# Kernel tuning notes

Hardware: AMD Instinct MI355X
Metric: run time of the kernel (lower is better)

The kernel has to match this reference:

```python
"""One inference step of a 2-layer hybrid decoder trunk (RetNet retention / Hawk RG-LRU interleaved,
macaron half-step SwiGLU FFNs, DeepNorm post-LayerNorm), run for a prompt group and a sample group
that share all weights.

Inputs:
  x_prompt   (BATCH, SEQ, D_MODEL)        new sequences, positions 0..SEQ-1
  x_sample   (DEC_BATCH, DEC_SEQ, D_MODEL) new tokens at positions PAST_LEN..PAST_LEN+DEC_SEQ-1
  state_ret  (N_RET_LAYERS, DEC_BATCH, RET_HEADS, RET_DK, RET_DV)  retention recurrent state
  state_conv (N_REC_LAYERS, DEC_BATCH, CONV_W-1, D_RNN)            last conv-input rows
  state_lru  (N_REC_LAYERS, DEC_BATCH, D_RNN)                      RG-LRU hidden state
  weights (see setup_inputs)
Output tuple:
  (y_prompt (BATCH, SEQ, D_MODEL),
   y_sample (DEC_BATCH, DEC_SEQ, D_MODEL),
   new_ret_prompt  (N_RET_LAYERS, BATCH, RET_HEADS, RET_DK, RET_DV),
   new_conv_prompt (N_REC_LAYERS, BATCH, CONV_W-1, D_RNN),
   new_lru_prompt  (N_REC_LAYERS, BATCH, D_RNN),
   new_ret_sample  (N_RET_LAYERS, DEC_BATCH, RET_HEADS, RET_DK, RET_DV),
   new_conv_sample (N_REC_LAYERS, DEC_BATCH, CONV_W-1, D_RNN),
   new_lru_sample  (N_REC_LAYERS, DEC_BATCH, D_RNN))
"""
import math
import jax, jax.numpy as jnp
from jax import lax

D_MODEL = 1024
BATCH = 8
SEQ = 2048
DEPTH = 2
DEC_BATCH = 128
DEC_SEQ = 4
PAST_LEN = 16384

N_MIXERS = 2
N_RET_LAYERS = (DEPTH + 1) // 2
N_REC_LAYERS = DEPTH // 2
RET_HEADS = 4
RET_DK = D_MODEL // RET_HEADS
RET_DV = 2 * D_MODEL // RET_HEADS
RET_QK = RET_HEADS * RET_DK
RET_VDIM = RET_HEADS * RET_DV
RET_CHUNK = 128
ROPE_BASE = 10000.0
D_RNN = 1280
LRU_BLOCKS = 8
LRU_BS = D_RNN // LRU_BLOCKS
CONV_W = 4
LRU_C = 8.0
D_FF = 2816
ALPHA = (2.0 * DEPTH) ** 0.25
BETA = (8.0 * DEPTH) ** -0.25
LN_EPS = 1e-5
GN_EPS = 1e-6


def layer_norm(x, g, b):
    xf = x.astype(jnp.float32)
    mu = jnp.mean(xf, -1, keepdims=True)
    var = jnp.mean(jnp.square(xf - mu), -1, keepdims=True)
    return ((xf - mu) * lax.rsqrt(var + LN_EPS) * g + b).astype(x.dtype)


def swiglu(x, w_in, w_out):
    g, u = jnp.split(x @ w_in, 2, axis=-1)
    return (jax.nn.silu(g) * u) @ w_out


def rotary(x, pos):
    half = x.shape[-1] // 2
    inv = ROPE_BASE ** (-jnp.arange(half, dtype=jnp.float32) / half)
    ang = pos.astype(jnp.float32)[:, None] * inv[None, :]
    cos, sin = jnp.cos(ang), jnp.sin(ang)
    x1, x2 = x[..., :half], x[..., half:]
    return jnp.concatenate([x1 * cos - x2 * sin, x1 * sin + x2 * cos], axis=-1)


def retention_log_gamma():
    return jnp.log1p(-jnp.exp2(-5.0 - jnp.arange(RET_HEADS, dtype=jnp.float32)))


def retention_chunkwise(q, k, v, s0):
    B, H, T, dk = q.shape
    dv = v.shape[-1]
    C = math.gcd(T, RET_CHUNK)
    n = T // C
    lg = retention_log_gamma()
    idx = jnp.arange(C, dtype=jnp.float32)
    rel = idx[:, None] - idx[None, :]
    dmask = jnp.where(rel >= 0, jnp.exp(lg[:, None, None] * jnp.maximum(rel, 0.0)), 0.0)
    q_dec = jnp.exp(lg[:, None] * (idx + 1.0))[:, :, None]
    k_dec = jnp.exp(lg[:, None] * (C - 1.0 - idx))[:, :, None]
    chunk_dec = jnp.exp(lg * C)[:, None, None]

    def to_chunks(a):
        return a.reshape(B, H, n, C, a.shape[-1]).transpose(2, 0, 1, 3, 4)

    def step(s, qkv):
        qc, kc, vc = qkv
        scores = jnp.einsum('bhcd,bhed->bhce', qc, kc) * dmask
        o = (jnp.einsum('bhce,bhev->bhcv', scores, vc)
             + jnp.einsum('bhcd,bhdv->bhcv', qc * q_dec, s))
        s = s * chunk_dec + jnp.einsum('bhcd,bhcv->bhdv', kc * k_dec, vc)
        return s, o

    s, o = lax.scan(step, s0, (to_chunks(q), to_chunks(k), to_chunks(v)))
    o = o.transpose(1, 2, 0, 3, 4).reshape(B, H, T, dv)
    return o, s


def retention_mixer(x, pos, s0, w_in, gn_g, w_out):
    B, T, _ = x.shape
    proj = x @ w_in
    q, k, v, g = jnp.split(proj, [RET_QK, 2 * RET_QK, 2 * RET_QK + RET_VDIM], axis=-1)

    def heads(a, d):
        return a.reshape(B, T, RET_HEADS, d).transpose(0, 2, 1, 3).astype(jnp.float32)

    q = rotary(heads(q, RET_DK), pos)
    k = rotary(heads(k, RET_DK), pos) * (RET_DK ** -0.5)
    v = heads(v, RET_DV)
    o, s = retention_chunkwise(q, k, v, s0.astype(jnp.float32))
    mu = jnp.mean(o, -1, keepdims=True)
    var = jnp.mean(jnp.square(o - mu), -1, keepdims=True)
    o = ((o - mu) * lax.rsqrt(var + GN_EPS)).transpose(0, 2, 1, 3).reshape(B, T, RET_VDIM) * gn_g
    y = (jax.nn.silu(g.astype(jnp.float32)) * o).astype(x.dtype) @ w_out
    return y, s


def rglru_mixer(x, conv_buf, h0, w_in, conv_w, conv_b, w_a, b_a, w_i, b_i, lam, w_out):
    B, T, _ = x.shape
    gate_br, xb = jnp.split(x @ w_in, 2, axis=-1)
    gate_br = jax.nn.gelu(gate_br, approximate=True)
    xp = jnp.concatenate([conv_buf.astype(xb.dtype), xb], axis=1)
    xc = conv_b + sum(conv_w[j] * xp[:, j:j + T] for j in range(CONV_W))
    new_buf = xp[:, T:]
    xcb = xc.reshape(B, T, LRU_BLOCKS, LRU_BS)
    r = jax.nn.sigmoid(jnp.einsum('btni,nij->btnj', xcb, w_a).reshape(B, T, D_RNN) + b_a)
    i = jax.nn.sigmoid(jnp.einsum('btni,nij->btnj', xcb, w_i).reshape(B, T, D_RNN) + b_i)
    log_a = -LRU_C * r.astype(jnp.float32) * jax.nn.softplus(-lam.astype(jnp.float32))
    a = jnp.exp(log_a)
    u = jnp.sqrt(-jnp.expm1(2.0 * log_a)) * (i * xc).astype(jnp.float32)

    def step(h, au):
        a_t, u_t = au
        h = a_t * h + u_t
        return h, h

    h_last, hs = lax.scan(step, h0.astype(jnp.float32), (a.transpose(1, 0, 2), u.transpose(1, 0, 2)))
    hs = hs.transpose(1, 0, 2).astype(x.dtype)
    y = (gate_br * hs) @ w_out
    return y, new_buf, h_last


def trunk(x, pos, ret_states, conv_states, lru_states, ln_g, ln_b, ffn1_w_in, ffn1_w_out,
          ffn2_w_in, ffn2_w_out, ret_w_in, ret_gn_g, ret_w_out, rec_w_in, rec_conv_w, rec_conv_b,
          rec_w_a, rec_b_a, rec_w_i, rec_b_i, rec_lam, rec_w_out):
    new_ret, new_conv, new_lru = [], [], []
    for layer in range(DEPTH):
        j = layer // N_MIXERS
        x = layer_norm(ALPHA * x + 0.5 * swiglu(x, ffn1_w_in[layer], ffn1_w_out[layer]),
                       ln_g[layer, 0], ln_b[layer, 0])
        if layer % N_MIXERS == 0:
            m, s = retention_mixer(x, pos, ret_states[j], ret_w_in[j], ret_gn_g[j], ret_w_out[j])
            new_ret.append(s)
        else:
            m, cb, h = rglru_mixer(x, conv_states[j], lru_states[j], rec_w_in[j], rec_conv_w[j],
                                   rec_conv_b[j], rec_w_a[j], rec_b_a[j], rec_w_i[j], rec_b_i[j],
                                   rec_lam[j], rec_w_out[j])
            new_conv.append(cb)
            new_lru.append(h)
        x = layer_norm(ALPHA * x + m, ln_g[layer, 1], ln_b[layer, 1])
        x = layer_norm(ALPHA * x + 0.5 * swiglu(x, ffn2_w_in[layer], ffn2_w_out[layer]),
                       ln_g[layer, 2], ln_b[layer, 2])
    return x, jnp.stack(new_ret), jnp.stack(new_conv), jnp.stack(new_lru)


def setup_inputs(seed: int = 0) -> dict:
    key = jax.random.key(seed)
    ks = jax.random.split(key, 32)
    f32 = jnp.float32
    nrm = lambda k, shape, s: jax.random.normal(k, shape, f32) * s
    u = jax.random.uniform(ks[24], (N_REC_LAYERS, D_RNN), f32, 0.9, 0.999)
    a0 = u ** (1.0 / LRU_C)
    return {
        'x_prompt': nrm(ks[0], (BATCH, SEQ, D_MODEL), 1.0),
        'x_sample': nrm(ks[1], (DEC_BATCH, DEC_SEQ, D_MODEL), 1.0),
        'state_ret': nrm(ks[2], (N_RET_LAYERS, DEC_BATCH, RET_HEADS, RET_DK, RET_DV), 0.5),
        'state_conv': nrm(ks[3], (N_REC_LAYERS, DEC_BATCH, CONV_W - 1, D_RNN), 1.0),
        'state_lru': nrm(ks[4], (N_REC_LAYERS, DEC_BATCH, D_RNN), 0.5),
        'ln_g': 1.0 + nrm(ks[5], (DEPTH, 3, D_MODEL), 0.02),
        'ln_b': nrm(ks[6], (DEPTH, 3, D_MODEL), 0.02),
        'ffn1_w_in': nrm(ks[7], (DEPTH, D_MODEL, 2 * D_FF), D_MODEL ** -0.5),
        'ffn1_w_out': nrm(ks[8], (DEPTH, D_FF, D_MODEL), BETA * D_FF ** -0.5),
        'ffn2_w_in': nrm(ks[9], (DEPTH, D_MODEL, 2 * D_FF), D_MODEL ** -0.5),
        'ffn2_w_out': nrm(ks[10], (DEPTH, D_FF, D_MODEL), BETA * D_FF ** -0.5),
        'ret_w_in': nrm(ks[11], (N_RET_LAYERS, D_MODEL, 2 * RET_QK + 2 * RET_VDIM), D_MODEL ** -0.5),
        'ret_gn_g': 1.0 + nrm(ks[12], (N_RET_LAYERS, RET_VDIM), 0.02),
        'ret_w_out': nrm(ks[13], (N_RET_LAYERS, RET_VDIM, D_MODEL), BETA * RET_VDIM ** -0.5),
        'rec_w_in': nrm(ks[14], (N_REC_LAYERS, D_MODEL, 2 * D_RNN), D_MODEL ** -0.5),
        'rec_conv_w': nrm(ks[15], (N_REC_LAYERS, CONV_W, D_RNN), CONV_W ** -0.5),
        'rec_conv_b': nrm(ks[16], (N_REC_LAYERS, D_RNN), 0.02),
        'rec_w_a': nrm(ks[17], (N_REC_LAYERS, LRU_BLOCKS, LRU_BS, LRU_BS), LRU_BS ** -0.5),
        'rec_b_a': nrm(ks[18], (N_REC_LAYERS, D_RNN), 0.02),
        'rec_w_i': nrm(ks[19], (N_REC_LAYERS, LRU_BLOCKS, LRU_BS, LRU_BS), LRU_BS ** -0.5),
        'rec_b_i': nrm(ks[20], (N_REC_LAYERS, D_RNN), 0.02),
        'rec_lam': jnp.log(a0) - jnp.log1p(-a0),
        'rec_w_out': nrm(ks[21], (N_REC_LAYERS, D_RNN, D_MODEL), BETA * D_RNN ** -0.5),
    }


def reference(x_prompt, x_sample, state_ret, state_conv, state_lru, ln_g, ln_b, ffn1_w_in,
              ffn1_w_out, ffn2_w_in, ffn2_w_out, ret_w_in, ret_gn_g, ret_w_out, rec_w_in,
              rec_conv_w, rec_conv_b, rec_w_a, rec_b_a, rec_w_i, rec_b_i, rec_lam, rec_w_out):
    weights = (ln_g, ln_b, ffn1_w_in, ffn1_w_out, ffn2_w_in, ffn2_w_out, ret_w_in, ret_gn_g,
               ret_w_out, rec_w_in, rec_conv_w, rec_conv_b, rec_w_a, rec_b_a, rec_w_i, rec_b_i,
               rec_lam, rec_w_out)
    bp, tp, _ = x_prompt.shape
    ts = x_sample.shape[1]
    zero_ret = jnp.zeros((N_RET_LAYERS, bp, RET_HEADS, RET_DK, RET_DV), jnp.float32)
    zero_conv = jnp.zeros((N_REC_LAYERS, bp, CONV_W - 1, D_RNN), x_prompt.dtype)
    zero_lru = jnp.zeros((N_REC_LAYERS, bp, D_RNN), jnp.float32)
    pos_prompt = jnp.arange(tp, dtype=jnp.int32)
    y_prompt, ret_p, conv_p, lru_p = trunk(x_prompt, pos_prompt, zero_ret, zero_conv, zero_lru, *weights)
    pos_sample = PAST_LEN + jnp.arange(ts, dtype=jnp.int32)
    y_sample, ret_s, conv_s, lru_s = trunk(x_sample, pos_sample, state_ret, state_conv, state_lru, *weights)
    return (y_prompt, y_sample, ret_p, conv_p, lru_p, ret_s, conv_s, lru_s)
```

## Files before the change

kernel.hip:

```cpp
#include <hip/hip_runtime.h>
#include <hip/hip_cooperative_groups.h>
#include <cstdio>
namespace cg = cooperative_groups;

#ifndef PER_PHASE_LAUNCH
#define PER_PHASE_LAUNCH 0
#endif

#define LAS __attribute__((address_space(3)))
typedef unsigned short bf16_t;
typedef short bf16x8 __attribute__((ext_vector_type(8)));
typedef float f32x4 __attribute__((ext_vector_type(4)));
typedef float f32x2 __attribute__((ext_vector_type(2)));
typedef unsigned u32x2 __attribute__((ext_vector_type(2)));
typedef unsigned u32x4 __attribute__((ext_vector_type(4)));

constexpr int DM = 1024, MP = 16384, MS = 512, MT = 16896, DFF = 2816, NFF = 5632, RV = 2048, NRET = 6144, DRNN = 1280, NREC = 2560;
constexpr float ALPHA = 1.41421356237309515f;
constexpr int NTHR = 512;
constexpr int LDS_BYTES = 161792;

constexpr size_t O_Y = 0, O_RETP = 17301504, O_CONVP = 21495808, O_LRUP = 21526528, O_RETS = 21536768, O_CONVS = 88645632, O_LRUS = 89137152;

constexpr size_t al256(size_t x) { return (x + 255) & ~(size_t)255; }
// ... 32 lines not shown

#define otid() otid_(p.wv)
__device__ __forceinline__ int otid_(int wv) { int t = wv * 64 + (int)__builtin_amdgcn_mbcnt_hi(~0u, __builtin_amdgcn_mbcnt_lo(~0u, 0u)); asm volatile("" : "+v"(t)); return t; }
__device__ __forceinline__ unsigned pk_bf16(float lo, float hi) { unsigned r; asm("v_cvt_pk_bf16_f32 %0, %1, %2" : "=v"(r) : "v"(lo), "v"(hi)); return r; }
__device__ __forceinline__ float bf2f(bf16_t b) { return __uint_as_float(((unsigned)b) << 16); }
__device__ __forceinline__ float bflo(unsigned w) { return __uint_as_float(w << 16); }
__device__ __forceinline__ float bfhi(unsigned w) { return __uint_as_float(w & 0xffff0000u); }
__device__ __forceinline__ float sigmoid_(float x) { return __builtin_amdgcn_rcpf(1.0f + __expf(-x)); }
__device__ __forceinline__ float silu_(float x) { return x * sigmoid_(x); }
__device__ __forceinline__ float gelu_tanh_(float x) { return x * sigmoid_(1.5957691216057308f * (x + 0.044715f * x * x * x)); }
__device__ __forceinline__ float one_minus_exp(float x) {
    const float ps = x * (1.f + x * (0.5f + x * (1.f / 6.f + x * (1.f / 24.f + x * (1.f / 120.f + x * (1.f / 720.f + x * (1.f / 5040.f)))))));
    const float e = 1.f - __expf(x);
    return x > -0.5f ? -ps : e;
}
__device__ __forceinline__ f32x4 mfma16(bf16x8 a, bf16x8 b, f32x4 c) { return __builtin_amdgcn_mfma_f32_16x16x32_bf16(a, b, c, 0, 0, 0); }

constexpr int BM = 256, BK = 64, HALF = 128, HTB = HALF * BK * 2, NXCD = 8, WGM = 8;
__device__ __forceinline__ int lds_byte(int r, int c) { const int st = (r >> 4) * 2 + (c >> 5), rr = r & 15, cc = c & 31, ob = rr * 64 + cc * 2; return st * 1024 + (ob ^ (((ob >> 9) & 1) << 5)); }
__device__ __forceinline__ void stage_rc(int b, int& R, int& C) { const int st = b / 1024, sb = b % 1024, swz = sb ^ (((sb >> 9) & 1) << 5); R = (st >> 1) * 16 + swz / 64; C = (st & 1) * 32 + (swz % 64) / 2; }

struct Unit { int pm, pn; };
struct Sched {
    const char* A; const char* B; int nM, nN, nwg, nExtra, K, G, c, mode, upm, upn, ntl, ibase, iend; size_t koff;
    __device__ __forceinline__ void init(const void* A_, const void* B_, int M, int N, int K_, int extra) {
        A = (const char*)A_; B = (const char*)B_; nM = M / BM; nN = N / BM; nwg = nM * nN; nExtra = extra; K = K_; G = gridDim.x; mode = 0; upm = 0; upn = 0; ntl = K_ / BK; ibase = 0; iend = 1 << 20; koff = 0; }
    __device__ __forceinline__ void std_map(int wgid, int nwg_, int nM_, Unit& u) const {
        { const int q = nwg_ / NXCD, r = nwg_ % NXCD, xcd = wgid % NXCD, off = wgid / NXCD; wgid = (xcd < r ? xcd * (q + 1) : r * (q + 1) + (xcd - r) * q) + off; }
        const int nig = WGM * nN, gid = wgid / nig, fm = gid * WGM, gsz = (nM_ - fm) < WGM ? (nM_ - fm) : WGM;
        u.pm = fm + ((wgid % nig) % gsz); u.pn = (wgid % nig) / gsz;
    }
    __device__ __forceinline__ bool next(int i, Unit& u) const {
        i += ibase; if (i >= iend) return false;
        if (mode == 2) { u.pm = upm; u.pn = upn; return i == 0; }
        if (mode == 1) {
            int L;
            if (c >= 248) { if (i >= 3) return false; L = i * 256 + c; }
            else if (i < 5) L = i * 256 + c;
            else if (i == 5) { if (c < 172) L = 1280 + c; else if (c < 188) L = (3 + ((c - 172) & 1)) * 256 + 248 + ((c - 172) >> 1); else return false; }
            else return false;
            if (L < 44) { u.pm = 64 + L / 22; u.pn = L % 22; return true; }
            std_map(L - 44, 1408, 64, u); return true;
        }
        if (mode == 4) {
            const int L4 = i * 256 + c; if (L4 >= 660) return false;
            if (L4 < 20) { u.pm = 64 + L4 / 10; u.pn = L4 % 10; return true; }
            std_map(L4 - 20, 640, 64, u); return true;
        }
        if (mode == 3) {
// ... 13 lines not shown
    const int tid = otid_(wv_), wid = __builtin_amdgcn_readfirstlane(tid >> 6), lane = tid & 63, wr = wid >> 2, wc = wid & 3, fr = lane & 15, fq = lane >> 4;
    const int K = S.K, nt = S.ntl;
    unsigned voff[2];
#pragma unroll
    for (int i = 0; i < 2; ++i) { int R, C; stage_rc(tid * 16 + i * 8192, R, C); voff[i] = (unsigned)(R * K + C) * 2u; }
    const size_t kstep = (size_t)(BK * 2);
    const size_t hstep = (size_t)HALF * K * 2;
    const size_t tstep = 2 * hstep;
    const unsigned ldsw = (unsigned)wid * 1024u;
    const int aoff = lds_byte(wr * 64 + fr, fq * 8), boff = lds_byte(wc * 32 + fr, fq * 8);
#define G_SA(b, h) (((b) * 2 + (h)) * HTB)
#define G_SB(b, h) ((4 + (b) * 2 + (h)) * HTB)
#define G_STAGE(bufoff, gbase) do { _Pragma("unroll") for (int _i = 0; _i < 2; ++_i) \
        __builtin_amdgcn_global_load_lds((const unsigned*)((const char*)(gbase) + voff[_i]), (LAS unsigned*)(lds + (bufoff) + ldsw + _i * 8192), 16, 0, 0); } while (0)
#define G_LDA(dst, b, h) do { _Pragma("unroll") for (int m = 0; m < 4; ++m) _Pragma("unroll") for (int k = 0; k < 2; ++k) dst[m][k] = *(const LAS bf16x8*)(lds + G_SA(b, h) + aoff + m * 2048 + k * 1024); } while (0)
#define G_LDB(dst, b, h) do { _Pragma("unroll") for (int n = 0; n < 2; ++n) _Pragma("unroll") for (int k = 0; k < 2; ++k) dst[n][k] = *(const LAS bf16x8*)(lds + G_SB(b, h) + boff + n * 2048 + k * 1024); } while (0)
#define G_MMA(ai, bj, At, Bt) do { __builtin_amdgcn_s_setprio(1); _Pragma("unroll") for (int m = 0; m < 4; ++m) _Pragma("unroll") for (int n = 0; n < 2; ++n) _Pragma("unroll") for (int k = 0; k < 2; ++k) \
        acc[ai][bj][m][n] = __builtin_amdgcn_mfma_f32_16x16x32_bf16(Bt[n][k], At[m][k], acc[ai][bj][m][n], 0, 0, 0); __builtin_amdgcn_s_setprio(0); } while (0)
#define G_WAIT_V(n) asm volatile("s_waitcnt vmcnt(" #n ")" ::: "memory")
#define G_WAIT_L(n) asm volatile("s_waitcnt lgkmcnt(" #n ")" ::: "memory")
#define G_BAR __builtin_amdgcn_s_barrier()
#define G_SCHED __builtin_amdgcn_sched_barrier(0)
#define G_PTRS(u, pa, pb) do { if (SWAP && unit_swapped(u)) { const int wpn = (u).pn >= 24 ? (u).pn - 20 : (u).pn; pa = S.B + (size_t)wpn * tstep; pb = S.A + (size_t)(u).pm * tstep; } \
        else { pa = S.A + (size_t)(u).pm * tstep + S.koff; pb = S.B + (size_t)(u).pn * tstep + S.koff; } } while (0)
    Unit cur, nxt; int ui = 0;
    if (!S.next(0, cur)) return;
    f32x4 acc[2][2][4][2];
#pragma unroll
    for (int a = 0; a < 2; ++a)
#pragma unroll
        for (int b = 0; b < 2; ++b)
#pragma unroll
            for (int m = 0; m < 4; ++m)
#pragma unroll
                for (int n = 0; n < 2; ++n) acc[a][b][m][n] = (f32x4){0.f, 0.f, 0.f, 0.f};
    bf16x8 At[4][2], B0[2][2], B1[2][2];
    const char* cA; const char* cB; G_PTRS(cur, cA, cB);
    G_STAGE(G_SB(0, 0), cB); G_STAGE(G_SA(0, 0), cA); G_STAGE(G_SB(0, 1), cB + hstep); G_STAGE(G_SA(0, 1), cA + hstep);
    if (wr == 1) G_BAR;
    G_WAIT_V(4); G_BAR;
    G_STAGE(G_SB(1, 0), cB + kstep); G_STAGE(G_SA(1, 0), cA + kstep); G_STAGE(G_SB(1, 1), cB + hstep + kstep);
    G_WAIT_V(6); G_BAR;
    for (;;) {
        const bool has_next = S.next(ui + 1, nxt);
        const char* nA = cA; const char* nB = cB;
        if (has_next) G_PTRS(nxt, nA, nB);
        for (int t = 0; t < nt; t += 2) {
// ... 76 lines not shown
        mu[m] = mean; rs[m] = rsqrtf(var + 1e-5f);
    }
    asm volatile("" ::: "memory");
}
__device__ __forceinline__ void ln_tok4(const float* st, int tok0, int fr, float (&mu)[4], float (&rs)[4]) {
#pragma unroll
    for (int i = 0; i < 4; ++i) {
        const f32x2 v = *(const f32x2*)(st + (unsigned)((tok0 + i) * 32 + fr * 2));
        float s = v[0], q = v[1];
        s += __shfl_xor(s, 1); q += __shfl_xor(q, 1); s += __shfl_xor(s, 2); q += __shfl_xor(q, 2);
        s += __shfl_xor(s, 4); q += __shfl_xor(q, 4); s += __shfl_xor(s, 8); q += __shfl_xor(q, 8);
        const float mean = s * (1.0f / 1024.0f), var = q * (1.0f / 1024.0f) - mean * mean;
        mu[i] = mean; rs[i] = rsqrtf(var + 1e-5f);
    }
}

struct EpiFfnIn {
    bf16_t* h; const float* st; const float* c1; const float* c2; int ln;
    __device__ __forceinline__ void operator()(const f32x4 (&acc)[2][2][4][2], const Unit& u, int wr, int wc, int fr_, int fq_) const {
        int fr = fr_, fq = fq_; asm volatile("" : "+v"(fr), "+v"(fq));
        const int row0 = u.pm * BM + wr * 64 + fr;
        float mu[2][4], rs[2][4];
        if (ln) ln_rows(st, row0, fq, mu, rs);
#pragma unroll
        for (int n = 0; n < 2; ++n) {
            const int R = u.pn * BM + wc * 32 + n * 16 + fq * 4, hcol = u.pn * HALF + wc * 32 + n * 16 + fq * 4;
            f32x4 c1g = {0.f, 0.f, 0.f, 0.f}, c2g = c1g, c1u = c1g, c2u = c1g;
            if (ln) { c1g = *(const f32x4*)(c1 + R); c2g = *(const f32x4*)(c2 + R); c1u = *(const f32x4*)(c1 + R + HALF); c2u = *(const f32x4*)(c2 + R + HALF); }
#pragma unroll
            for (int ai = 0; ai < 2; ++ai)
#pragma unroll
                for (int m = 0; m < 4; ++m) {
                    f32x4 yg = acc[ai][0][m][n], yu = acc[ai][1][m][n];
                    if (ln) { yg = (yg - c1g * mu[ai][m]) * rs[ai][m] + c2g; yu = (yu - c1u * mu[ai][m]) * rs[ai][m] + c2u; }
                    u32x2 w; w[0] = pk_bf16(silu_(yg[0]) * yu[0], silu_(yg[1]) * yu[1]); w[1] = pk_bf16(silu_(yg[2]) * yu[2], silu_(yg[3]) * yu[3]);
                    *(u32x2*)(h + (size_t)(row0 + ai * HALF + m * 16) * DFF + hcol) = w;
                }
        }
    }
};

template <bool SPLIT> struct EpiOutT {
    float* pre; bf16_t* xb; const float* st_prev; float* st_new; const float* g; const float* b; const float* xp; const float* xs; float scale; int raw;
    __device__ __forceinline__ void operator()(const f32x4 (&acc)[2][2][4][2], const Unit& u, int wr, int wc, int fr_, int fq_) const {
        int fr = fr_, fq = fq_; asm volatile("" : "+v"(fr), "+v"(fq));
        const int row0 = u.pm * BM + wr * 64 + fr, col0 = u.pn * BM + wc * 32 + fq * 4;
        const int tile = (u.pm - 64) * 4 + u.pn;
        const float* mypart = SPLIT ? pre + (size_t)tile * 65536 + (((wr * 4 + wc) * 64 + fq * 16 + fr) * 4) : nullptr;
        unsigned* pflag = (unsigned*)((unsigned char*)xb - WS_XB16 + WS_BAR) + 113 + tile;
        if (SPLIT) {
            while (__hip_atomic_load(pflag, __ATOMIC_RELAXED, __HIP_MEMORY_SCOPE_AGENT) < 8u) __builtin_amdgcn_s_sleep(4);
            __builtin_amdgcn_fence(__ATOMIC_ACQUIRE, "agent"); asm volatile("s_waitcnt vmcnt(0)" ::: "memory");
        }
        float mu[2][4], rs[2][4];
        if (!raw) ln_rows(st_prev, row0, fq, mu, rs);
        float s[2][4], q[2][4];
#pragma unroll
        for (int ai = 0; ai < 2; ++ai)
#pragma unroll
            for (int m = 0; m < 4; ++m) { s[ai][m] = 0.f; q[ai][m] = 0.f; }
        const float* xr = (u.pm < 64) ? xp : xs - (size_t)MP * DM;
#pragma unroll
        for (int bj = 0; bj < 2; ++bj)
#pragma unroll
            for (int n = 0; n < 2; ++n) {
                const int col = col0 + bj * HALF + n * 16;
                f32x4 g4 = {1.f, 1.f, 1.f, 1.f}, b4 = {0.f, 0.f, 0.f, 0.f};
                if (!raw) { g4 = *(const f32x4*)(g + col); b4 = *(const f32x4*)(b + col); }
#pragma unroll
                for (int ai = 0; ai < 2; ++ai)
#pragma unroll
                    for (int m = 0; m < 4; ++m) {
                        const size_t off = (size_t)(row0 + ai * HALF + m * 16) * DM + col;
                        f32x4 r4;
                        if (raw) r4 = *(const f32x4*)(xr + off);
                        else { const u32x2 pw = *(const u32x2*)(xb + off); const f32x4 p4 = {bflo(pw[0]), bfhi(pw[0]), bflo(pw[1]), bfhi(pw[1])}; r4 = (p4 - mu[ai][m]) * rs[ai][m] * g4 + b4; }
                        f32x4 av = acc[ai][bj][m][n];
                        if (SPLIT) av += *(const f32x4*)(mypart + (((ai * 2 + bj) * 4 + m) * 2 + n) * 2048);
                        const f32x4 v = r4 * ALPHA + av * scale;
                        u32x2 w; w[0] = pk_bf16(v[0], v[1]); w[1] = pk_bf16(v[2], v[3]);
                        *(u32x2*)(xb + off) = w;
                        s[ai][m] += (v[0] + v[1]) + (v[2] + v[3]);
                        q[ai][m] += (v[0] * v[0] + v[1] * v[1]) + (v[2] * v[2] + v[3] * v[3]);
                    }
            }
#pragma unroll
        for (int ai = 0; ai < 2; ++ai)
#pragma unroll
            for (int m = 0; m < 4; ++m) {
                float ss = s[ai][m], qq = q[ai][m];
                ss += __shfl_xor(ss, 16); qq += __shfl_xor(qq, 16); ss += __shfl_xor(ss, 32); qq += __shfl_xor(qq, 32);
                if (fq == 0) *(f32x2*)(st_new + (size_t)(row0 + ai * HALF + m * 16) * 32 + (u.pn * 4 + wc) * 2) = (f32x2){ss, qq};
            }
    }
};
typedef EpiOutT<false> EpiOut;


struct EpiPart {
    float* part; unsigned* pflag;
    __device__ __forceinline__ void operator()(const f32x4 (&acc)[2][2][4][2], const Unit& u, int wr, int wc, int fr_, int fq_) const {
        int fr = fr_, fq = fq_; asm volatile("" : "+v"(fr), "+v"(fq));
        float* mypart = part + (((wr * 4 + wc) * 64 + fq * 16 + fr) * 4);
#pragma unroll
        for (int ai = 0; ai < 2; ++ai)
#pragma unroll
            for (int bj = 0; bj < 2; ++bj)
#pragma unroll
                for (int m = 0; m < 4; ++m)
#pragma unroll
                    for (int n = 0; n < 2; ++n) *(f32x4*)(mypart + (((ai * 2 + bj) * 4 + m) * 2 + n) * 2048) = acc[ai][bj][m][n];
        __builtin_amdgcn_fence(__ATOMIC_RELEASE, "agent");
        asm volatile("s_waitcnt vmcnt(0)" ::: "memory");
        if (fr == 0 && fq == 0) __hip_atomic_fetch_add(pflag, 1u, __ATOMIC_RELAXED, __HIP_MEMORY_SCOPE_AGENT);
    }
};

struct EpiRetIn {
    unsigned char* ws;
    __device__ __forceinline__ void operator()(const f32x4 (&acc)[2][2][4][2], const Unit& u, int wr, int wc, int fr_, int fq_) const {
        int fr = fr_, fq = fq_; asm volatile("" : "+v"(fr), "+v"(fq));
        bf16_t* const q = (bf16_t*)(ws + WS_ACT + A_Q); bf16_t* const k = (bf16_t*)(ws + WS_ACT + A_K); bf16_t* const kT = (bf16_t*)(ws + WS_ACT + A_KT);
        bf16_t* const vT = (bf16_t*)(ws + WS_ACT + A_VT); bf16_t* const vs = (bf16_t*)(ws + WS_ACT + A_VS); bf16_t* const sg = (bf16_t*)(ws + WS_ACT + A_SG);
        const float* const st = (const float*)(ws + WS_STATS); const float* const c1 = (const float*)(ws + WS_C_RETIN); const float* const c2 = c1 + NRET;
        const float* const cosn = (const float*)(ws + WS_COS); const float* const sinn = (const float*)(ws + WS_SIN);
        const float* const cost = (const float*)(ws + WS_COST); const float* const sint = (const float*)(ws + WS_SINT);
        if (!unit_swapped(u)) {
            const int row0 = u.pm * BM + wr * 64 + fr;
            if (u.pn < 8) {
                const int hd = u.pn & 3; bf16_t* dst = (u.pn < 4) ? q : k; const float osc = (u.pn < 4) ? 1.0f : 0.0625f;
#pragma unroll
                for (int ai = 0; ai < 2; ++ai) {
                    float mu[4], rs[4]; ln_rows4(st, row0 + ai * HALF, fq, mu, rs);
#pragma unroll
                    for (int n = 0; n < 2; ++n) {
                        const int j = wc * 32 + n * 16 + fq * 4, R = u.pn * BM + j;
                        const f32x4 c1a = *(const f32x4*)(c1 + R), c2a = *(const f32x4*)(c2 + R), c1b = *(const f32x4*)(c1 + R + HALF), c2b = *(const f32x4*)(c2 + R + HALF);
// ... 117 lines not shown
            for (int n = 0; n < 2; ++n) {
                const int R = u.pn * BM + bj * HALF + wc * 32 + n * 16 + fq * 4;
                const f32x4 c1a = *(const f32x4*)(c1 + R), c2a = *(const f32x4*)(c2 + R);
#pragma unroll
                for (int ai = 0; ai < 2; ++ai)
#pragma unroll
                    for (int m = 0; m < 4; ++m) {
                        const int row = row0 + ai * HALF + m * 16;
                        f32x4 y = (acc[ai][bj][m][n] - c1a * mu[ai][m]) * rs[ai][m] + c2a;
                        if (isg) {
                            u32x2 w; w[0] = pk_bf16(gelu_tanh_(y[0]), gelu_tanh_(y[1])); w[1] = pk_bf16(gelu_tanh_(y[2]), gelu_tanh_(y[3]));
                            *(u32x2*)(gate + (size_t)row * DRNN + R) = w;
                        } else {
                            const int ch = R - DRNN;
                            *(f32x4*)(xbr + (size_t)row * DRNN + ch) = y;
                            if (row < MP) { const int t = row & 2047; if (t >= 2045) *(f32x4*)(out + O_CONVP + (size_t)((row >> 11) * 3 + (t - 2045)) * DRNN + ch) = y; }
                            else { const int sr = row - MP, t = sr & 3; if (t >= 1) *(f32x4*)(out + O_CONVS + (size_t)((sr >> 2) * 3 + (t - 1)) * DRNN + ch) = y; }
                        }
                    }
            }
    }
};

__device__ __forceinline__ void prep_wtask(const float* W, int K, int N, int n0, int k0, int klen, bf16_t* Bt, int rbase, const float* g, const float* b, float* c1, float* c2, LAS unsigned char* lds, const int tid) {
    const int cn = tid & 63, kr = tid >> 6;
    LAS bf16_t* T = (LAS bf16_t*)lds;
    LAS float* red = (LAS float*)(lds + 16640);
    float c1a = 0.f, c2a = 0.f;
    float v[16], vn[16];
#pragma unroll
    for (int kk = 0; kk < 16; ++kk) v[kk] = W[(size_t)(k0 + kk * 8 + kr) * N + n0 + cn];
    for (int kb = k0; kb < k0 + klen; kb += 128) {
        if (kb + 128 < k0 + klen) {
#pragma unroll
            for (int kk = 0; kk < 16; ++kk) vn[kk] = W[(size_t)(kb + 128 + kk * 8 + kr) * N + n0 + cn];
        }
#pragma unroll
        for (int kk = 0; kk < 16; ++kk) {
            const int row = kb + kk * 8 + kr;
            float wv = v[kk];
            if (g) { wv = v[kk] * g[row]; c2a += v[kk] * b[row]; }
            const unsigned r = pk_bf16(wv, wv) & 0xffffu;
            if (g) c1a += __uint_as_float(r << 16);
            T[cn * 130 + kk * 8 + kr] = (bf16_t)r;
        }
        __syncthreads();
#pragma unroll
        for (int h2 = 0; h2 < 2; ++h2) {
            const int orow = tid >> 3, ch = (tid & 7) + h2 * 8;
            const LAS unsigned* src = (const LAS unsigned*)(T + orow * 130 + ch * 8);
            u32x4 w; w[0] = src[0]; w[1] = src[1]; w[2] = src[2]; w[3] = src[3];
            *(u32x4*)(Bt + (size_t)(rbase + orow) * K + kb + ch * 8) = w;
        }
        __syncthreads();
#pragma unroll
        for (int kk = 0; kk < 16; ++kk) v[kk] = vn[kk];
    }
    if (g) {
        red[kr * 64 + cn] = c1a; red[512 + kr * 64 + cn] = c2a;
        __syncthreads();
        if (tid < 64) { float s1 = 0.f, s2 = 0.f;
#pragma unroll
            for (int r = 0; r < 8; ++r) { s1 += red[r * 64 + tid]; s2 += red[512 + r * 64 + tid]; }
            c1[rbase + tid] = s1; c2[rbase + tid] = s2; }
        __syncthreads();
    }
}
__device__ __forceinline__ int ffn_rowmap(int n0) { return n0 < DFF ? (n0 >> 7) * 256 + (n0 & 127) : ((n0 - DFF) >> 7) * 256 + 128 + ((n0 - DFF) & 127); }

__device__ __forceinline__ int prep_decode(int list, int a) {
    if (list == 1) {
        if (a < 88) return a;
        if (a < 176) return 176 + (a - 88);
        if (a < 208) return 488 + (a - 176);
        if (a < 240) return 552 + (a - 208);
        if (a < 240 + 2625) return 680 + (a - 240);
        return 4105;
    }
    if (list == 2) {
        if (a < 88) return 88 + a;
        if (a < 176) return 264 + (a - 88);
        if (a < 216) return 448 + (a - 176);
        if (a < 248) return 520 + (a - 216);
        if (a < 280) return 584 + (a - 248);
        if (a < 312) return 648 + (a - 280);
        if (a < 344) return 616 + (a - 312);
        return 3305 + (a - 344);
// ... 2 lines not shown
    return a;
}
__device__ __forceinline__ void phase_prep(const Params& p, LAS unsigned char* lds, const int list, const int first, const int stride) {
    unsigned char* ws = p.ws;
    const int tid = otid();
    constexpr int T_FIN = 88 * 4, T_RETIN = 96, T_RECIN = 40, T_FOUT = 16 * 2 * 4, T_RETOUT = 32, T_RECOUT = 32;
    constexpr int T_W = T_FIN + T_RETIN + T_RECIN + T_FOUT + T_RETOUT + T_RECOUT;
    constexpr int T_X = (MT * DM) / 8192;
    constexpr int T_ROPE = 513, T_WAI = 800, T_MISC = 1;
    constexpr int T_ALL = T_W + T_X + T_ROPE + T_WAI + T_MISC;
    const int n_tasks = list == 0 ? T_ALL : list == 1 ? 2866 : list == 2 ? 1144 : 96;
    for (int a_ = first; a_ < n_tasks; a_ += stride) {
        const int t = prep_decode(list, a_);
        if (t < T_W) {
            int q = t;
            if (q < T_FIN) {
                const int w = q / 88, nt = q % 88;
                const float* W = (w < 2 ? p.ffn1_w_in : p.ffn2_w_in) + (size_t)(w & 1) * DM * NFF;
                bf16_t* Bt = (bf16_t*)(ws + (w == 0 ? WS_WF1IN0 : w == 1 ? WS_WF1IN1 : w == 2 ? WS_WF2IN0 : WS_WF2IN1));
                const float* g = nullptr; const float* b = nullptr; float* c1 = nullptr;
                if (w == 1) { g = p.ln_g + (0 * 3 + 2) * DM; b = p.ln_b + (0 * 3 + 2) * DM; c1 = (float*)(ws + WS_C_F1IN1); }
                if (w == 2) { g = p.ln_g + (0 * 3 + 1) * DM; b = p.ln_b + (0 * 3 + 1) * DM; c1 = (float*)(ws + WS_C_F2IN0); }
                if (w == 3) { g = p.ln_g + (1 * 3 + 1) * DM; b = p.ln_b + (1 * 3 + 1) * DM; c1 = (float*)(ws + WS_C_F2IN1); }
                prep_wtask(W, DM, NFF, nt * 64, 0, DM, Bt, ffn_rowmap(nt * 64), g, b, c1, c1 + NFF, lds, tid);
                continue;
            }
            q -= T_FIN;
            if (q < T_RETIN) { float* c1 = (float*)(ws + WS_C_RETIN);
                prep_wtask(p.ret_w_in, DM, NRET, q * 64, 0, DM, (bf16_t*)(ws + WS_WRETIN), q * 64, p.ln_g + 0, p.ln_b + 0, c1, c1 + NRET, lds, tid); continue; }
            q -= T_RETIN;
            if (q < T_RECIN) { float* c1 = (float*)(ws + WS_C_RECIN);
                prep_wtask(p.rec_w_in, DM, NREC, q * 64, 0, DM, (bf16_t*)(ws + WS_WRECIN), q * 64, p.ln_g + 3 * DM, p.ln_b + 3 * DM, c1, c1 + NREC, lds, tid); continue; }
            q -= T_RECIN;
            if (q < T_FOUT) {
                const int w = q / 32, r = q % 32, nt = r / 2, kc = r % 2;
                const float* W = (w < 2 ? p.ffn1_w_out : p.ffn2_w_out) + (size_t)(w & 1) * DFF * DM;
                bf16_t* Bt = (bf16_t*)(ws + (w == 0 ? WS_WF1OUT0 : w == 1 ? WS_WF1OUT1 : w == 2 ? WS_WF2OUT0 : WS_WF2OUT1));
                prep_wtask(W, DFF, DM, nt * 64, kc * 1408, 1408, Bt, nt * 64, nullptr, nullptr, nullptr, nullptr, lds, tid); continue;
            }
            q -= T_FOUT;
            if (q < T_RETOUT) { prep_wtask(p.ret_w_out, RV, DM, (q >> 1) * 64, (q & 1) * 1024, 1024, (bf16_t*)(ws + WS_WRETOUT), (q >> 1) * 64, nullptr, nullptr, nullptr, nullptr, lds, tid); continue; }
            q -= T_RETOUT;
            prep_wtask(p.rec_w_out, DRNN, DM, (q >> 1) * 64, (q & 1) * 640, 640, (bf16_t*)(ws + WS_WRECOUT), (q >> 1) * 64, nullptr, nullptr, nullptr, nullptr, lds, tid);
            continue;
        }
        int q = t - T_W;
        if (q < T_X) {
// ... 252 lines not shown
    __syncthreads();
    const float mean = (gs[2 * t] + gs[2 * t + 1]) * (1.0f / 512.0f);
    const f32x4 dv = o4 - mean;
    float qv = (dv[0] * dv[0] + dv[1] * dv[1]) + (dv[2] * dv[2] + dv[3] * dv[3]);
#pragma unroll
    for (int m = 1; m < 64; m <<= 1) qv += __shfl_xor(qv, m);
    if (lane == 0) gs[8 + wid] = qv;
    __syncthreads();
    const float rstd = rsqrtf((gs[8 + 2 * t] + gs[8 + 2 * t + 1]) * (1.0f / 512.0f) + 1e-6f);
    const int row = MP + b * 4 + t, col = hd * 512 + cgi * 4;
    const f32x4 gg = *(const f32x4*)(p.ret_gn_g + col);
    const u32x2 sw = *(const u32x2*)((const bf16_t*)(ws + WS_ACT + A_SG) + (size_t)row * 2048 + col);
    const f32x4 sgv = {bflo(sw[0]), bfhi(sw[0]), bflo(sw[1]), bfhi(sw[1])};
    const f32x4 y = dv * rstd * gg * sgv;
    u32x2 w; w[0] = pk_bf16(y[0], y[1]); w[1] = pk_bf16(y[2], y[3]);
    *(u32x2*)((bf16_t*)(ws + WS_ACT + A_OG) + (size_t)row * 2048 + col) = w;
    __syncthreads();
}

__device__ __forceinline__ void phase_gn(const Params& p) {
    unsigned char* ws = p.ws;
    const int tid = otid(), wid = tid >> 6, lane = tid & 63;
    const bf16_t* o = (const bf16_t*)(ws + WS_ACT + A_O); const bf16_t* sg = (const bf16_t*)(ws + WS_ACT + A_SG); bf16_t* og = (bf16_t*)(ws + WS_ACT + A_OG);
    const int nb = gridDim.x == 256 ? 240 : (int)gridDim.x;
    for (int t0 = (p.vb * 8 + wid) * 4; t0 < MP * 4; t0 += nb * 32) {
        u32x4 ow[4], sw[4]; size_t off[4];
#pragma unroll
        for (int r = 0; r < 4; ++r) { const int t = t0 + r; off[r] = (size_t)(t >> 2) * 2048 + (t & 3) * 512 + lane * 8; ow[r] = *(const u32x4*)(o + off[r]); sw[r] = *(const u32x4*)(sg + off[r]); }
#pragma unroll
        for (int r = 0; r < 4; ++r) {
            const int hd = (t0 + r) & 3;
            float x[8];
#pragma unroll
            for (int i = 0; i < 4; ++i) { x[2 * i] = bflo(ow[r][i]); x[2 * i + 1] = bfhi(ow[r][i]); }
            float s = 0.f;
#pragma unroll
            for (int i = 0; i < 8; ++i) s += x[i];
#pragma unroll
            for (int m = 1; m < 64; m <<= 1) s += __shfl_xor(s, m);
            const float mean = s * (1.0f / 512.0f);
            float q = 0.f;
#pragma unroll
            for (int i = 0; i < 8; ++i) { x[i] -= mean; q += x[i] * x[i]; }
#pragma unroll
            for (int m = 1; m < 64; m <<= 1) q += __shfl_xor(q, m);
            const float rstd = rsqrtf(q * (1.0f / 512.0f) + 1e-6f);
            const f32x4 g0 = *(const f32x4*)(p.ret_gn_g + hd * 512 + lane * 8), g1 = *(const f32x4*)(p.ret_gn_g + hd * 512 + lane * 8 + 4);
// ... 254 lines not shown
    unsigned* ctr = (unsigned*)(ws + WS_BAR) + 16 * (1 + (ph == 1 ? 0 : ph == 7 ? 1 : ph == 9 ? 2 : 3));
    Sched S; S.c = p.vb; S.init(ws + WS_XB16, ws + wo, MT, NFF, DM, 0); if (special) S.mode = 1;
    EpiFfnIn E{(bf16_t*)(ws + WS_ACT + A_H), ST(sti), (const float*)(ws + co), (const float*)(ws + co) + NFF, ph != 1};
    gemm_phase<false>(lds, S, E, p.wv, special ? ctr : nullptr);
    if (special && ph == 1 && p.vb >= 188 && p.vb < 248) phase_prep(p, lds, 3, p.vb - 188, 60);
    if (special && p.vb >= 248) {
        if (p.wv == 0) { while (__hip_atomic_load(ctr, __ATOMIC_RELAXED, __HIP_MEMORY_SCOPE_AGENT) < 44u * 8u) __builtin_amdgcn_s_sleep(8); }
        __syncthreads();
        __builtin_amdgcn_fence(__ATOMIC_ACQUIRE, "agent");
        asm volatile("s_waitcnt vmcnt(0)" ::: "memory");
        const int su = p.vb - 248;
        Sched S2; S2.c = p.vb; S2.init(ws + WS_ACT + A_H, ws + ffn_out_w(ph + 1), MT, DM, DFF, 0); S2.mode = 2; S2.upm = 64 + (su >> 2); S2.upn = su & 3;
        const EpiOut E2 = make_epi_ffn_out(p, ph + 1);
        gemm_phase<false>(lds, S2, E2, p.wv);
    }
}
__device__ __forceinline__ void run_ffn_out(const Params& p, LAS unsigned char* lds, int ph) {
    unsigned char* ws = p.ws;
    const bool special = gridDim.x == 256;
    Sched S; S.c = p.vb; S.init(ws + WS_ACT + A_H, ws + ffn_out_w(ph), special ? MP : MT, DM, DFF, 0);
    const EpiOut E = make_epi_ffn_out(p, ph);
    gemm_phase<false>(lds, S, E, p.wv);
}
__device__ __forceinline__ void run_mix_out(const Params& p, LAS unsigned char* lds, int ph, int M_rows, int only_sample_unit, int khalf = -1) {
    unsigned char* ws = p.ws;
    const bool ret = ph == 6;
    Sched S; S.c = p.vb; S.init(ws + WS_ACT + (ret ? A_OG : A_HG), ws + (ret ? WS_WRETOUT : WS_WRECOUT), M_rows, DM, ret ? RV : DRNN, 0);
    if (only_sample_unit >= 0) { S.mode = 2; S.upm = 64 + (only_sample_unit >> 2); S.upn = only_sample_unit & 3; }
    const int lni = ret ? 0 : 3;
    EpiOut E{(float*)(ws + WS_PRE), (bf16_t*)(ws + WS_XB16), ST(lni), ST(lni + 1), p.ln_g + lni * DM, p.ln_b + lni * DM, p.x_prompt, p.x_sample, 1.0f, 0};
    if (khalf >= 0) {
        S.ntl = S.ntl / 2; S.koff = (size_t)khalf * S.ntl * BK * 2;
        float* part = (float*)(ws + WS_PRE) + (size_t)only_sample_unit * 65536; unsigned* pflag = (unsigned*)(ws + WS_BAR) + 113 + only_sample_unit;
        if (khalf == 1) { EpiPart EP{part, pflag}; gemm_phase<false>(lds, S, EP, p.wv); return; }
        EpiOutT<true> ES{E.pre, E.xb, E.st_prev, E.st_new, E.g, E.b, E.xp, E.xs, E.scale, E.raw};
        gemm_phase<false>(lds, S, ES, p.wv); return;
    }
    gemm_phase<false>(lds, S, E, p.wv);
}

__global__ void __launch_bounds__(NTHR) fwd_megakernel(Params p_) {
    Params p = p_; p.wv = __builtin_amdgcn_readfirstlane((int)(threadIdx.x >> 6));
    extern __shared__ __attribute__((aligned(16))) unsigned char lds_raw[];
    LAS unsigned char* lds = (LAS unsigned char*)lds_raw;
    const int lo = (int)p.ph_lo, hi = (int)p.ph_hi;
    p.vb = (int)blockIdx.x; p.xcc = 0; p.nloc = 0; p.nx = 0;
    if (hi - lo > 1) {
        unsigned* cen = (unsigned*)(p.ws + WS_BAR) + 96;
        const unsigned xcc = (unsigned)__builtin_amdgcn_s_getreg((3 << 11) | 20) & 0xFu;
        unsigned rank = 0;
        if (threadIdx.x == 0) rank = __hip_atomic_fetch_add(cen + (xcc & 7u), 1u, __ATOMIC_RELAXED, __HIP_MEMORY_SCOPE_AGENT);
        rank = (unsigned)__builtin_amdgcn_readfirstlane((int)rank);
        cg::this_grid().sync();
        bool ok = gridDim.x == 256 && xcc < 8u;
#pragma unroll
        for (int j = 0; j < 8; ++j) ok = ok && (__hip_atomic_load(cen + j, __ATOMIC_RELAXED, __HIP_MEMORY_SCOPE_AGENT) == 32u);
        LAS unsigned* sh = (LAS unsigned*)lds;
        if (threadIdx.x == 0) sh[0] = rank;
        __syncthreads();
        const unsigned r0 = sh[0];
        __syncthreads();
        if (ok) { p.vb = __builtin_amdgcn_readfirstlane((int)(r0 * 8u + xcc)); p.xcc = (int)xcc; p.nloc = 32; p.nx = 8; }
    }
    unsigned bk = 0;
#define PHASE(ph, ...) if (lo <= (ph) && (ph) < hi) { __VA_ARGS__; if ((ph) + 1 < hi) grid_barrier(p, bk++); }
    PHASE(0, phase_prep(p, lds, gridDim.x == 256 ? 1 : 0, p.vb, (int)gridDim.x))
    PHASE(1, run_ffn_in(p, lds, 1))
    PHASE(2, run_ffn_out(p, lds, 2))
    PHASE(3, { unsigned char* ws = p.ws; const bool special = gridDim.x == 256; unsigned* ctr = (unsigned*)(ws + WS_BAR) + 80;
               Sched S; S.c = p.vb; S.init(ws + WS_XB16, ws + WS_WRETIN, MT, NRET, DM, 0); if (special) S.mode = 3; EpiRetIn E{ws};
               if (!special) gemm_phase<true>(lds, S, E, p.wv, nullptr);
               else {
                   const int rb = 1 + (p.vb % 6);
                   S.iend = rb; gemm_phase<true>(lds, S, E, p.wv, ctr);
                   if (p.wv == 0) { while (__hip_atomic_load(ctr, __ATOMIC_RELAXED, __HIP_MEMORY_SCOPE_AGENT) < 48u * 8u) __builtin_amdgcn_s_sleep(8);
                                    __builtin_amdgcn_fence(__ATOMIC_ACQUIRE, "agent"); asm volatile("s_waitcnt vmcnt(0)" ::: "memory"); }
                   __syncthreads();
                   for (int su = p.vb; su < 512; su += 256) ret_sample_unit<8>(p, su, lds);
                   S.ibase = rb; S.iend = 1 << 20; gemm_phase<true>(lds, S, E, p.wv, ctr);
                   if (p.vb >= 48) phase_prep(p, lds, 2, p.vb - 48, 208);
               } })
    PHASE(4, { const int nu = gridDim.x == 256 ? 256 : 768; for (int u = p.vb; u < nu; u += gridDim.x) { if (u < 256) ret_prompt_unit(p, u, lds); else ret_sample_unit<4>(p, u - 256, lds); } })
    PHASE(5, { if (gridDim.x == 256 && p.vb >= 240) run_mix_out(p, lds, 6, MT, (p.vb - 240) >> 1, (p.vb - 240) & 1); else phase_gn(p); })
    PHASE(6, run_mix_out(p, lds, 6, gridDim.x == 256 ? MP : MT, -1))
    PHASE(7, run_ffn_in(p, lds, 7))
    PHASE(8, run_ffn_out(p, lds, 8))
    PHASE(9, run_ffn_in(p, lds, 9))
    PHASE(10, run_ffn_out(p, lds, 10))
    PHASE(11, { unsigned char* ws = p.ws; const bool special = gridDim.x == 256; unsigned* ctr = (unsigned*)(ws + WS_BAR) + 112;
                Sched S; S.c = p.vb; S.init(ws + WS_XB16, ws + WS_WRECIN, MT, NREC, DM, 0); if (special) S.mode = 4;
                EpiRecIn E{(bf16_t*)(ws + WS_ACT + A_GATE), (float*)(ws + WS_ACT + A_XBR), p.out, ST(3), (const float*)(ws + WS_C_RECIN), (const float*)(ws + WS_C_RECIN) + NREC};
                gemm_phase<false>(lds, S, E, p.wv, special ? ctr : nullptr);
                if (special && p.vb >= 224) {
                    if (p.wv == 0) { while (__hip_atomic_load(ctr, __ATOMIC_RELAXED, __HIP_MEMORY_SCOPE_AGENT) < 20u * 8u) __builtin_amdgcn_s_sleep(8);
                                     __builtin_amdgcn_fence(__ATOMIC_ACQUIRE, "agent"); asm volatile("s_waitcnt vmcnt(0)" ::: "memory"); }
                    __syncthreads();
                    rglru_unit(p, 1024 + (p.vb - 224), lds);
                } })
    PHASE(12, { if (gridDim.x != 256) { for (int u = p.vb; u < 1056; u += gridDim.x) rglru_unit(p, u, lds); }
                else if (p.vb >= 248) { run_mix_out(p, lds, 13, MT, p.vb - 248); rglru_unit(p, p.vb + 512, lds); rglru_unit(p, p.vb + 768, lds); }
                else {
                    for (int sl = 0; sl < 5; ++sl) {
                        int u;
                        if (p.vb < 8) u = sl == 0 ? 248 + p.vb : p.vb + 256 * (sl - 1);
                        else if (p.vb < 16) u = sl == 0 ? p.vb : (sl == 1 ? 248 + (p.vb - 8) + 256 : p.vb + 256 * (sl - 1));
                        else u = sl < 4 ? p.vb + 256 * sl : -1;
// ... 39 lines not shown
```

Measured before the change: 2.393 ms.

## Drop split-K sample mix-out and widen FFN hidden stores via permuted weight rows

```diff
diff --git a/kernel.hip b/kernel.hip
--- a/kernel.hip
+++ b/kernel.hip
@@ -78,9 +78,9 @@
 
 struct Unit { int pm, pn; };
 struct Sched {
-    const char* A; const char* B; int nM, nN, nwg, nExtra, K, G, c, mode, upm, upn, ntl, ibase, iend; size_t koff;
+    const char* A; const char* B; int nM, nN, nwg, nExtra, K, G, c, mode, upm, upn, ntl, ibase, iend;
     __device__ __forceinline__ void init(const void* A_, const void* B_, int M, int N, int K_, int extra) {
-        A = (const char*)A_; B = (const char*)B_; nM = M / BM; nN = N / BM; nwg = nM * nN; nExtra = extra; K = K_; G = gridDim.x; mode = 0; upm = 0; upn = 0; ntl = K_ / BK; ibase = 0; iend = 1 << 20; koff = 0; }
+        A = (const char*)A_; B = (const char*)B_; nM = M / BM; nN = N / BM; nwg = nM * nN; nExtra = extra; K = K_; G = gridDim.x; mode = 0; upm = 0; upn = 0; ntl = K_ / BK; ibase = 0; iend = 1 << 20; }
     __device__ __forceinline__ void std_map(int wgid, int nwg_, int nM_, Unit& u) const {
         { const int q = nwg_ / NXCD, r = nwg_ % NXCD, xcd = wgid % NXCD, off = wgid / NXCD; wgid = (xcd < r ? xcd * (q + 1) : r * (q + 1) + (xcd - r) * q) + off; }
         const int nig = WGM * nN, gid = wgid / nig, fm = gid * WGM, gsz = (nM_ - fm) < WGM ? (nM_ - fm) : WGM;
@@ -140,7 +140,7 @@
 #define G_BAR __builtin_amdgcn_s_barrier()
 #define G_SCHED __builtin_amdgcn_sched_barrier(0)
 #define G_PTRS(u, pa, pb) do { if (SWAP && unit_swapped(u)) { const int wpn = (u).pn >= 24 ? (u).pn - 20 : (u).pn; pa = S.B + (size_t)wpn * tstep; pb = S.A + (size_t)(u).pm * tstep; } \
-        else { pa = S.A + (size_t)(u).pm * tstep + S.koff; pb = S.B + (size_t)(u).pn * tstep + S.koff; } } while (0)
+        else { pa = S.A + (size_t)(u).pm * tstep; pb = S.B + (size_t)(u).pn * tstep; } } while (0)
     Unit cur, nxt; int ui = 0;
     if (!S.next(0, cur)) return;
     f32x4 acc[2][2][4][2];
@@ -263,9 +263,10 @@
         const int row0 = u.pm * BM + wr * 64 + fr;
         float mu[2][4], rs[2][4];
         if (ln) ln_rows(st, row0, fq, mu, rs);
+        u32x2 hold[2][4];
 #pragma unroll
         for (int n = 0; n < 2; ++n) {
-            const int R = u.pn * BM + wc * 32 + n * 16 + fq * 4, hcol = u.pn * HALF + wc * 32 + n * 16 + fq * 4;
+            const int R = u.pn * BM + wc * 32 + n * 16 + fq * 4;
             f32x4 c1g = {0.f, 0.f, 0.f, 0.f}, c2g = c1g, c1u = c1g, c2u = c1g;
             if (ln) { c1g = *(const f32x4*)(c1 + R); c2g = *(const f32x4*)(c2 + R); c1u = *(const f32x4*)(c1 + R + HALF); c2u = *(const f32x4*)(c2 + R + HALF); }
 #pragma unroll
@@ -275,24 +276,19 @@
                     f32x4 yg = acc[ai][0][m][n], yu = acc[ai][1][m][n];
                     if (ln) { yg = (yg - c1g * mu[ai][m]) * rs[ai][m] + c2g; yu = (yu - c1u * mu[ai][m]) * rs[ai][m] + c2u; }
                     u32x2 w; w[0] = pk_bf16(silu_(yg[0]) * yu[0], silu_(yg[1]) * yu[1]); w[1] = pk_bf16(silu_(yg[2]) * yu[2], silu_(yg[3]) * yu[3]);
-                    *(u32x2*)(h + (size_t)(row0 + ai * HALF + m * 16) * DFF + hcol) = w;
+                    if (n == 0) hold[ai][m] = w;
+                    else { const u32x4 w4 = {hold[ai][m][0], hold[ai][m][1], w[0], w[1]};
+                           *(u32x4*)(h + (size_t)(row0 + ai * HALF + m * 16) * DFF + u.pn * HALF + wc * 32 + fq * 8) = w4; }
                 }
         }
     }
 };
 
-template <bool SPLIT> struct EpiOutT {
+struct EpiOut {
     float* pre; bf16_t* xb; const float* st_prev; float* st_new; const float* g; const float* b; const float* xp; const float* xs; float scale; int raw;
     __device__ __forceinline__ void operator()(const f32x4 (&acc)[2][2][4][2], const Unit& u, int wr, int wc, int fr_, int fq_) const {
         int fr = fr_, fq = fq_; asm volatile("" : "+v"(fr), "+v"(fq));
         const int row0 = u.pm * BM + wr * 64 + fr, col0 = u.pn * BM + wc * 32 + fq * 4;
-        const int tile = (u.pm - 64) * 4 + u.pn;
-        const float* mypart = SPLIT ? pre + (size_t)tile * 65536 + (((wr * 4 + wc) * 64 + fq * 16 + fr) * 4) : nullptr;
-        unsigned* pflag = (unsigned*)((unsigned char*)xb - WS_XB16 + WS_BAR) + 113 + tile;
-        if (SPLIT) {
-            while (__hip_atomic_load(pflag, __ATOMIC_RELAXED, __HIP_MEMORY_SCOPE_AGENT) < 8u) __builtin_amdgcn_s_sleep(4);
-            __builtin_amdgcn_fence(__ATOMIC_ACQUIRE, "agent"); asm volatile("s_waitcnt vmcnt(0)" ::: "memory");
-        }
         float mu[2][4], rs[2][4];
         if (!raw) ln_rows(st_prev, row0, fq, mu, rs);
         float s[2][4], q[2][4];
@@ -316,9 +312,7 @@
                         f32x4 r4;
                         if (raw) r4 = *(const f32x4*)(xr + off);
                         else { const u32x2 pw = *(const u32x2*)(xb + off); const f32x4 p4 = {bflo(pw[0]), bfhi(pw[0]), bflo(pw[1]), bfhi(pw[1])}; r4 = (p4 - mu[ai][m]) * rs[ai][m] * g4 + b4; }
-                        f32x4 av = acc[ai][bj][m][n];
-                        if (SPLIT) av += *(const f32x4*)(mypart + (((ai * 2 + bj) * 4 + m) * 2 + n) * 2048);
-                        const f32x4 v = r4 * ALPHA + av * scale;
+                        const f32x4 v = r4 * ALPHA + acc[ai][bj][m][n] * scale;
                         u32x2 w; w[0] = pk_bf16(v[0], v[1]); w[1] = pk_bf16(v[2], v[3]);
                         *(u32x2*)(xb + off) = w;
                         s[ai][m] += (v[0] + v[1]) + (v[2] + v[3]);
@@ -333,27 +327,6 @@
                 ss += __shfl_xor(ss, 16); qq += __shfl_xor(qq, 16); ss += __shfl_xor(ss, 32); qq += __shfl_xor(qq, 32);
                 if (fq == 0) *(f32x2*)(st_new + (size_t)(row0 + ai * HALF + m * 16) * 32 + (u.pn * 4 + wc) * 2) = (f32x2){ss, qq};
             }
-    }
-};
-typedef EpiOutT<false> EpiOut;
-
-
-struct EpiPart {
-    float* part; unsigned* pflag;
-    __device__ __forceinline__ void operator()(const f32x4 (&acc)[2][2][4][2], const Unit& u, int wr, int wc, int fr_, int fq_) const {
-        int fr = fr_, fq = fq_; asm volatile("" : "+v"(fr), "+v"(fq));
-        float* mypart = part + (((wr * 4 + wc) * 64 + fq * 16 + fr) * 4);
-#pragma unroll
-        for (int ai = 0; ai < 2; ++ai)
-#pragma unroll
-            for (int bj = 0; bj < 2; ++bj)
-#pragma unroll
-                for (int m = 0; m < 4; ++m)
-#pragma unroll
-                    for (int n = 0; n < 2; ++n) *(f32x4*)(mypart + (((ai * 2 + bj) * 4 + m) * 2 + n) * 2048) = acc[ai][bj][m][n];
-        __builtin_amdgcn_fence(__ATOMIC_RELEASE, "agent");
-        asm volatile("s_waitcnt vmcnt(0)" ::: "memory");
-        if (fr == 0 && fq == 0) __hip_atomic_fetch_add(pflag, 1u, __ATOMIC_RELAXED, __HIP_MEMORY_SCOPE_AGENT);
     }
 };
 
@@ -517,7 +490,7 @@
     }
 };
 
-__device__ __forceinline__ void prep_wtask(const float* W, int K, int N, int n0, int k0, int klen, bf16_t* Bt, int rbase, const float* g, const float* b, float* c1, float* c2, LAS unsigned char* lds, const int tid) {
+__device__ __forceinline__ void prep_wtask(const float* W, int K, int N, int n0, int k0, int klen, bf16_t* Bt, int rbase, const float* g, const float* b, float* c1, float* c2, LAS unsigned char* lds, const int tid, const bool perm = false) {
     const int cn = tid & 63, kr = tid >> 6;
     LAS bf16_t* T = (LAS bf16_t*)lds;
     LAS float* red = (LAS float*)(lds + 16640);
@@ -545,7 +518,8 @@
             const int orow = tid >> 3, ch = (tid & 7) + h2 * 8;
             const LAS unsigned* src = (const LAS unsigned*)(T + orow * 130 + ch * 8);
             u32x4 w; w[0] = src[0]; w[1] = src[1]; w[2] = src[2]; w[3] = src[3];
-            *(u32x4*)(Bt + (size_t)(rbase + orow) * K + kb + ch * 8) = w;
+            const int oslot = perm ? (orow & 32) + 16 * ((orow >> 2) & 1) + 4 * ((orow >> 3) & 3) + (orow & 3) : orow;
+            *(u32x4*)(Bt + (size_t)(rbase + oslot) * K + kb + ch * 8) = w;
         }
         __syncthreads();
 #pragma unroll
@@ -557,7 +531,8 @@
         if (tid < 64) { float s1 = 0.f, s2 = 0.f;
 #pragma unroll
             for (int r = 0; r < 8; ++r) { s1 += red[r * 64 + tid]; s2 += red[512 + r * 64 + tid]; }
-            c1[rbase + tid] = s1; c2[rbase + tid] = s2; }
+            const int cslot = perm ? (tid & 32) + 16 * ((tid >> 2) & 1) + 4 * ((tid >> 3) & 3) + (tid & 3) : tid;
+            c1[rbase + cslot] = s1; c2[rbase + cslot] = s2; }
         __syncthreads();
     }
 }
@@ -606,7 +581,7 @@
                 if (w == 1) { g = p.ln_g + (0 * 3 + 2) * DM; b = p.ln_b + (0 * 3 + 2) * DM; c1 = (float*)(ws + WS_C_F1IN1); }
                 if (w == 2) { g = p.ln_g + (0 * 3 + 1) * DM; b = p.ln_b + (0 * 3 + 1) * DM; c1 = (float*)(ws + WS_C_F2IN0); }
                 if (w == 3) { g = p.ln_g + (1 * 3 + 1) * DM; b = p.ln_b + (1 * 3 + 1) * DM; c1 = (float*)(ws + WS_C_F2IN1); }
-                prep_wtask(W, DM, NFF, nt * 64, 0, DM, Bt, ffn_rowmap(nt * 64), g, b, c1, c1 + NFF, lds, tid);
+                prep_wtask(W, DM, NFF, nt * 64, 0, DM, Bt, ffn_rowmap(nt * 64), g, b, c1, c1 + NFF, lds, tid, true);
                 continue;
             }
             q -= T_FIN;
@@ -905,7 +880,7 @@
     unsigned char* ws = p.ws;
     const int tid = otid(), wid = tid >> 6, lane = tid & 63;
     const bf16_t* o = (const bf16_t*)(ws + WS_ACT + A_O); const bf16_t* sg = (const bf16_t*)(ws + WS_ACT + A_SG); bf16_t* og = (bf16_t*)(ws + WS_ACT + A_OG);
-    const int nb = gridDim.x == 256 ? 240 : (int)gridDim.x;
+    const int nb = gridDim.x == 256 ? 248 : (int)gridDim.x;
     for (int t0 = (p.vb * 8 + wid) * 4; t0 < MP * 4; t0 += nb * 32) {
         u32x4 ow[4], sw[4]; size_t off[4];
 #pragma unroll
@@ -1206,20 +1181,13 @@
     const EpiOut E = make_epi_ffn_out(p, ph);
     gemm_phase<false>(lds, S, E, p.wv);
 }
-__device__ __forceinline__ void run_mix_out(const Params& p, LAS unsigned char* lds, int ph, int M_rows, int only_sample_unit, int khalf = -1) {
+__device__ __forceinline__ void run_mix_out(const Params& p, LAS unsigned char* lds, int ph, int M_rows, int only_sample_unit) {
     unsigned char* ws = p.ws;
     const bool ret = ph == 6;
     Sched S; S.c = p.vb; S.init(ws + WS_ACT + (ret ? A_OG : A_HG), ws + (ret ? WS_WRETOUT : WS_WRECOUT), M_rows, DM, ret ? RV : DRNN, 0);
     if (only_sample_unit >= 0) { S.mode = 2; S.upm = 64 + (only_sample_unit >> 2); S.upn = only_sample_unit & 3; }
     const int lni = ret ? 0 : 3;
     EpiOut E{(float*)(ws + WS_PRE), (bf16_t*)(ws + WS_XB16), ST(lni), ST(lni + 1), p.ln_g + lni * DM, p.ln_b + lni * DM, p.x_prompt, p.x_sample, 1.0f, 0};
-    if (khalf >= 0) {
-        S.ntl = S.ntl / 2; S.koff = (size_t)khalf * S.ntl * BK * 2;
-        float* part = (float*)(ws + WS_PRE) + (size_t)only_sample_unit * 65536; unsigned* pflag = (unsigned*)(ws + WS_BAR) + 113 + only_sample_unit;
-        if (khalf == 1) { EpiPart EP{part, pflag}; gemm_phase<false>(lds, S, EP, p.wv); return; }
-        EpiOutT<true> ES{E.pre, E.xb, E.st_prev, E.st_new, E.g, E.b, E.xp, E.xs, E.scale, E.raw};
-        gemm_phase<false>(lds, S, ES, p.wv); return;
-    }
     gemm_phase<false>(lds, S, E, p.wv);
 }
 
@@ -1265,7 +1233,7 @@
                    if (p.vb >= 48) phase_prep(p, lds, 2, p.vb - 48, 208);
                } })
     PHASE(4, { const int nu = gridDim.x == 256 ? 256 : 768; for (int u = p.vb; u < nu; u += gridDim.x) { if (u < 256) ret_prompt_unit(p, u, lds); else ret_sample_unit<4>(p, u - 256, lds); } })
-    PHASE(5, { if (gridDim.x == 256 && p.vb >= 240) run_mix_out(p, lds, 6, MT, (p.vb - 240) >> 1, (p.vb - 240) & 1); else phase_gn(p); })
+    PHASE(5, { if (gridDim.x == 256 && p.vb >= 248) run_mix_out(p, lds, 6, MT, p.vb - 248); else phase_gn(p); })
     PHASE(6, run_mix_out(p, lds, 6, gridDim.x == 256 ? MP : MT, -1))
     PHASE(7, run_ffn_in(p, lds, 7))
     PHASE(8, run_ffn_out(p, lds, 8))
```

Result: faster. 2.336 ms (-2.4%).
